# Performance work log

Measured on AMD Instinct MI355X. Metric: run time of the kernel, lower is better.

## Reference

```python
import math
import jax, jax.numpy as jnp
from jax import lax

D_MODEL = 2048
BATCH = 4
SEQ = 2048
DEPTH = 2
DEC_BATCH = 128
DEC_SEQ = 8

MIX_WIDTH = D_MODEL
M_WIDTH = MIX_WIDTH // 2
M_HEADS = 4
M_DK = M_WIDTH // M_HEADS
M_DV = M_WIDTH // M_HEADS
S_WIDTH = MIX_WIDTH - M_WIDTH
S_HEADDIM = 64
S_HEADS = S_WIDTH // S_HEADDIM
S_GROUPS = 2
S_STATE = 128
S_CONV = 4
S_CONV_DIM = S_WIDTH + 2 * S_GROUPS * S_STATE
D_FF = ((8 * D_MODEL) // 3 + 127) // 128 * 128
FFN_CONV = 3
CHUNK = 64
ALPHA = (2 * DEPTH) ** 0.25
BETA = (8 * DEPTH) ** -0.25
LN_EPS = 1e-5
GN_EPS = 1e-6
SPLIT_SIZES = (M_WIDTH, M_WIDTH, M_WIDTH, M_WIDTH, M_HEADS, M_HEADS, S_WIDTH, S_CONV_DIM, S_HEADS)
IN_DIM = M_WIDTH * 4 + M_HEADS * 2 + S_WIDTH + S_CONV_DIM + S_HEADS


def split_columns(u, sizes):
    idx = []
    acc = 0
    for s in sizes[:-1]:
        acc += s
        idx.append(acc)
    return jnp.split(u, idx, axis=-1)


def layer_norm(x, g, b):
    xf = x.astype(jnp.float32)
    mu = jnp.mean(xf, axis=-1, keepdims=True)
    var = jnp.mean(jnp.square(xf - mu), axis=-1, keepdims=True)
    return ((xf - mu) * lax.rsqrt(var + LN_EPS) * g + b).astype(x.dtype)


def causal_dwconv(xp, w, bias):
    K = w.shape[0]
    T = xp.shape[1] - K + 1
    out = xp[:, 0:T] * w[0]
    for j in range(1, K):
        out = out + xp[:, j:j + T] * w[j]
    return out + bias


def chunk_len(T):
    return CHUNK if T % CHUNK == 0 else T


def to_chunks(a, L):
    B, T = a.shape[0], a.shape[1]
    return jnp.moveaxis(a.reshape((B, T // L, L) + a.shape[2:]), 1, 0)


def from_chunks(a):
    nc, B, L = a.shape[0], a.shape[1], a.shape[2]
    return jnp.moveaxis(a, 0, 1).reshape((B, nc * L) + a.shape[3:])


def mlstm_chunk(carry, inp):
    C, n, m = carry
    q, k, v, ig, lf = inp
    L = q.shape[1]
    causal = jnp.tril(jnp.ones((L, L), dtype=bool))[None, :, :, None]
    b = jnp.cumsum(lf, axis=1)
    log_w = jnp.where(causal, b[:, :, None, :] - b[:, None, :, :] + ig[:, None, :, :], -jnp.inf)
    log_inter = b + m[:, None, :]
    m_t = jnp.maximum(log_inter, jnp.max(log_w, axis=2))
    w_intra = jnp.exp(log_w - m_t[:, :, None, :])
    w_inter = jnp.exp(log_inter - m_t)
    s = jnp.einsum('bthd,bshd->btsh', q, k) * w_intra
    num = jnp.einsum('btsh,bshe->bthe', s, v) + w_inter[..., None] * jnp.einsum('bthd,bhde->bthe', q, C)
    den = jnp.sum(s, axis=2) + w_inter * jnp.einsum('bthd,bhd->bth', q, n)
    h = num / jnp.maximum(jnp.abs(den), jnp.exp(-m_t))[..., None]
    m_end = m_t[:, -1]
    w_end = jnp.exp(b[:, -1:, :] - b + ig - m_end[:, None, :])
    decay = jnp.exp(b[:, -1] + m - m_end)
    C_new = decay[..., None, None] * C + jnp.einsum('bsh,bshd,bshe->bhde', w_end, k, v)
    n_new = decay[..., None] * n + jnp.einsum('bsh,bshd->bhd', w_end, k)
    return (C_new, n_new, m_end), h


def mlstm_mixer(q, k, v, o_pre, i_pre, f_pre, b_i, b_f, norm_w, C0, n0, m0):
    f32 = jnp.float32
    B, T = q.shape[0], q.shape[1]
    q = q.reshape(B, T, M_HEADS, M_DK).astype(f32)
    k = k.reshape(B, T, M_HEADS, M_DK).astype(f32) * (M_DK ** -0.5)
    v = v.reshape(B, T, M_HEADS, M_DV).astype(f32)
    ig = (i_pre + b_i).astype(f32)
    lf = jax.nn.log_sigmoid((f_pre + b_f).astype(f32))
    L = chunk_len(T)
    xs = (to_chunks(q, L), to_chunks(k, L), to_chunks(v, L), to_chunks(ig, L), to_chunks(lf, L))
    (C, n, m), h = lax.scan(mlstm_chunk, (C0.astype(f32), n0.astype(f32), m0.astype(f32)), xs)
    h = from_chunks(h)
    mu = jnp.mean(h, axis=-1, keepdims=True)
    var = jnp.mean(jnp.square(h - mu), axis=-1, keepdims=True)
    hn = ((h - mu) * lax.rsqrt(var + GN_EPS)).reshape(B, T, M_WIDTH) * norm_w.astype(f32)
    out = hn * jax.nn.sigmoid(o_pre.astype(f32))
    return out, C, n, m


def ssd_chunk(S, inp):
    xs, dt, a, Bm, Cm = inp
    L = xs.shape[1]
    causal = jnp.tril(jnp.ones((L, L), dtype=bool))[None, :, :, None, None]
    b = jnp.cumsum(a, axis=1)
    decay = jnp.exp(jnp.where(causal, b[:, :, None] - b[:, None], -jnp.inf))
    cb = jnp.einsum('btgn,bsgn->btsg', Cm, Bm)
    mw = cb[..., None] * decay * dt[:, None]
    y = jnp.einsum('btsgh,bsghp->btghp', mw, xs) + jnp.exp(b)[..., None] * jnp.einsum('btgn,bghpn->btghp', Cm, S)
    w_end = jnp.exp(b[:, -1:] - b) * dt
    S_new = jnp.exp(b[:, -1])[..., None, None] * S + jnp.einsum('bsgh,bsgn,bsghp->bghpn', w_end, Bm, xs)
    return S_new, y


def ssd_mixer(z, xbc, dt_pre, conv_w, conv_b, dt_bias, A_log, D_skip, norm_w, S0, conv0):
    f32 = jnp.float32
    B, T = z.shape[0], z.shape[1]
    HG = S_HEADS // S_GROUPS
    xp = jnp.concatenate([conv0.astype(xbc.dtype), xbc], axis=1)
    conv_new = xp[:, -(S_CONV - 1):]
    xbc = jax.nn.silu(causal_dwconv(xp, conv_w, conv_b)).astype(f32)
    xs, Bm, Cm = jnp.split(xbc, [S_WIDTH, S_WIDTH + S_GROUPS * S_STATE], axis=-1)
    xs = xs.reshape(B, T, S_GROUPS, HG, S_HEADDIM)
    Bm = Bm.reshape(B, T, S_GROUPS, S_STATE)
    Cm = Cm.reshape(B, T, S_GROUPS, S_STATE)
    dt = jax.nn.softplus(dt_pre.astype(f32) + dt_bias.astype(f32)).reshape(B, T, S_GROUPS, HG)
    A = -jnp.exp(A_log.astype(f32)).reshape(S_GROUPS, HG)
    a = dt * A
    L = chunk_len(T)
    S0 = S0.astype(f32).reshape(B, S_GROUPS, HG, S_HEADDIM, S_STATE)
    inp = (to_chunks(xs, L), to_chunks(dt, L), to_chunks(a, L), to_chunks(Bm, L), to_chunks(Cm, L))
    S, y = lax.scan(ssd_chunk, S0, inp)
    y = from_chunks(y) + D_skip.astype(f32).reshape(S_GROUPS, HG)[..., None] * xs
    g = (y.reshape(B, T, S_WIDTH) * jax.nn.silu(z.astype(f32))).reshape(B, T, S_GROUPS, S_WIDTH // S_GROUPS)
    g = g * lax.rsqrt(jnp.mean(jnp.square(g), axis=-1, keepdims=True) + GN_EPS)
    out = g.reshape(B, T, S_WIDTH) * norm_w.astype(f32)
    return out, S.reshape(B, S_HEADS, S_HEADDIM, S_STATE), conv_new


def conv_ffn(x, w_up, conv_w, conv_b, w_down, buf):
    up = x @ w_up
    xp = jnp.concatenate([buf.astype(up.dtype), up], axis=1)
    buf_new = xp[:, -(FFN_CONV - 1):]
    c = causal_dwconv(xp, conv_w, conv_b)
    g, val = jnp.split(c, 2, axis=-1)
    return (jax.nn.silu(g) * val) @ w_down, buf_new


def layer(x, st, p):
    C0, n0, m0, S0, sconv0, fconv0 = st
    (w_in, b_i, b_f, m_norm_w, s_conv_w, s_conv_b, dt_bias, A_log, D_skip, s_norm_w, w_out,
     ln1_g, ln1_b, w_up, f_conv_w, f_conv_b, w_down, ln2_g, ln2_b) = p
    u = x @ w_in
    q, k, v, o_pre, i_pre, f_pre, z, xbc, dt_pre = split_columns(u, SPLIT_SIZES)
    h_m, C, n, m = mlstm_mixer(q, k, v, o_pre, i_pre, f_pre, b_i, b_f, m_norm_w, C0, n0, m0)
    h_s, S, sconv = ssd_mixer(z, xbc, dt_pre, s_conv_w, s_conv_b, dt_bias, A_log, D_skip, s_norm_w, S0, sconv0)
    mix = jnp.concatenate([h_m, h_s], axis=-1).astype(x.dtype) @ w_out
    x = layer_norm(ALPHA * x + mix, ln1_g, ln1_b)
    f, fconv = conv_ffn(x, w_up, f_conv_w, f_conv_b, w_down, fconv0)
    x = layer_norm(ALPHA * x + f, ln2_g, ln2_b)
    return x, (C, n, m, S, sconv, fconv)


def trunk(x, states, params):
    new = [[] for _ in states]
    for l in range(DEPTH):
        st_l = tuple(s[l] for s in states)
        p_l = tuple(w[l] for w in params)
        x, ns = layer(x, st_l, p_l)
        for j in range(len(ns)):
            new[j].append(ns[j])
    return x, tuple(jnp.stack(a, axis=0) for a in new)


def setup_inputs(seed: int = 0) -> dict:
    key = jax.random.key(seed)
    ks = iter(jax.random.split(key, 40))
    f32 = jnp.float32

    def nrm(shape, scale):
        return scale * jax.random.normal(next(ks), shape, f32)

    x_prompt = nrm((BATCH, SEQ, D_MODEL), 1.0)
    x_sample = nrm((DEC_BATCH, DEC_SEQ, D_MODEL), 1.0)
    state_mlstm_C = nrm((DEPTH, DEC_BATCH, M_HEADS, M_DK, M_DV), 0.5)
    state_mlstm_n = nrm((DEPTH, DEC_BATCH, M_HEADS, M_DK), 0.5)
    state_mlstm_m = nrm((DEPTH, DEC_BATCH, M_HEADS), 1.0)
    state_ssm = nrm((DEPTH, DEC_BATCH, S_HEADS, S_HEADDIM, S_STATE), 0.5)
    state_ssm_conv = nrm((DEPTH, DEC_BATCH, S_CONV - 1, S_CONV_DIM), 1.0)
    state_ffn_conv = nrm((DEPTH, DEC_BATCH, FFN_CONV - 1, 2 * D_FF), 1.0)
    w_in = nrm((DEPTH, D_MODEL, IN_DIM), D_MODEL ** -0.5)
    mlstm_b_i = nrm((DEPTH, M_HEADS), 0.1)
    mlstm_b_f = jnp.linspace(3.0, 6.0, M_HEADS, dtype=f32)[None, :] + nrm((DEPTH, M_HEADS), 0.1)
    mlstm_norm_w = 1.0 + nrm((DEPTH, M_WIDTH), 0.02)
    ssm_conv_w = nrm((DEPTH, S_CONV, S_CONV_DIM), S_CONV ** -0.5)
    ssm_conv_b = nrm((DEPTH, S_CONV_DIM), 0.02)
    dt0 = jnp.exp(jax.random.uniform(next(ks), (DEPTH, S_HEADS), f32, math.log(1e-3), math.log(1e-1)))
    ssm_dt_bias = dt0 + jnp.log(-jnp.expm1(-dt0))
    ssm_A_log = jnp.log(jax.random.uniform(next(ks), (DEPTH, S_HEADS), f32, 1.0, 16.0))
    ssm_D = 1.0 + nrm((DEPTH, S_HEADS), 0.1)
    ssm_norm_w = 1.0 + nrm((DEPTH, S_WIDTH), 0.02)
    w_out = nrm((DEPTH, MIX_WIDTH, D_MODEL), BETA * MIX_WIDTH ** -0.5)
    ln1_g = 1.0 + nrm((DEPTH, D_MODEL), 0.02)
    ln1_b = nrm((DEPTH, D_MODEL), 0.02)
    ffn_w_up = nrm((DEPTH, D_MODEL, 2 * D_FF), D_MODEL ** -0.5)
    ffn_conv_w = nrm((DEPTH, FFN_CONV, 2 * D_FF), FFN_CONV ** -0.5)
    ffn_conv_b = nrm((DEPTH, 2 * D_FF), 0.02)
    ffn_w_down = nrm((DEPTH, D_FF, D_MODEL), BETA * D_FF ** -0.5)
    ln2_g = 1.0 + nrm((DEPTH, D_MODEL), 0.02)
    ln2_b = nrm((DEPTH, D_MODEL), 0.02)
    return {'x_prompt': x_prompt, 'x_sample': x_sample,
            'state_mlstm_C': state_mlstm_C, 'state_mlstm_n': state_mlstm_n, 'state_mlstm_m': state_mlstm_m,
            'state_ssm': state_ssm, 'state_ssm_conv': state_ssm_conv, 'state_ffn_conv': state_ffn_conv,
            'w_in': w_in, 'mlstm_b_i': mlstm_b_i, 'mlstm_b_f': mlstm_b_f, 'mlstm_norm_w': mlstm_norm_w,
            'ssm_conv_w': ssm_conv_w, 'ssm_conv_b': ssm_conv_b, 'ssm_dt_bias': ssm_dt_bias,
# ... rest of the reference not shown
```

## Files before the change

### kernel.hip

```cpp
#include <hip/hip_runtime.h>
#include <hip/hip_cooperative_groups.h>
#include <cstdio>
namespace cg = cooperative_groups;

#ifndef MK_MULTI
#define MK_MULTI 0
#endif
#ifndef PROBE_REP
#define PROBE_REP -99
#endif
#ifndef PROBE_SYNCS
#define PROBE_SYNCS 0
#endif

#define DEV __device__ __forceinline__
#define LAS __attribute__((address_space(3)))
typedef unsigned short bf16_t;
typedef short bf16x8 __attribute__((ext_vector_type(8)));
typedef float f32x4 __attribute__((ext_vector_type(4)));
typedef float f32x2 __attribute__((ext_vector_type(2)));
typedef unsigned u32x4 __attribute__((ext_vector_type(4)));
typedef unsigned u32x2 __attribute__((ext_vector_type(2)));

constexpr int D = 2048, NPR = 8192, NSM = 1024, NTOK = 9216, INP = 6912, IN_DIM = 6680, DFF = 5504, DFF2 = 11008;
// ... 17 lines not shown
constexpr size_t O_SSC = O_SS + (size_t)2 * 128 * 16 * 64 * 128;
constexpr size_t O_SFC = O_SSC + (size_t)2 * 128 * 3 * 1536;

constexpr size_t WS_WIN = 0;
constexpr size_t WS_WOUT = WS_WIN + (size_t)2 * INP * D * 2;
constexpr size_t WS_WUP = WS_WOUT + (size_t)2 * D * D * 2;
constexpr size_t WS_WDN = WS_WUP + (size_t)2 * DFF2 * D * 2;
constexpr size_t WS_XB = WS_WDN + (size_t)2 * D * DFF * 2;
constexpr size_t WS_XF = WS_XB + (size_t)NTOK * D * 2;
constexpr size_t WS_XBC = WS_XF;
constexpr size_t WS_U = WS_XF + (size_t)NTOK * D * 4;
constexpr size_t WS_MIXIN = WS_U + (size_t)NTOK * INP * 2;
constexpr size_t WS_MIXF = WS_MIXIN + (size_t)NTOK * D * 2;
constexpr size_t WS_UP = WS_MIXF + (size_t)NTOK * D * 4;
constexpr size_t WS_ACT = WS_UP + (size_t)NTOK * DFF2 * 2;
constexpr size_t WS_PART = WS_ACT + (size_t)NTOK * DFF * 2;
constexpr size_t WS_SMALL = WS_PART + (size_t)8 * NSM * D * 4;
constexpr size_t WS_DBUF = WS_UP;
constexpr size_t WS_SBUF = WS_UP + (size_t)512 * 65536 * 4;
constexpr size_t WS_CT = WS_ACT;
constexpr size_t WS_ST = WS_ACT + (size_t)512 * 65536 * 2;
static_assert(WS_SBUF + (size_t)2048 * 8192 * 4 <= WS_ACT, "alias");
static_assert(WS_ST + (size_t)2048 * 8192 * 2 <= WS_PART, "alias");
constexpr size_t WS_NLOC = WS_SMALL;
constexpr size_t WS_NST = WS_NLOC + (size_t)512 * 256 * 4;
constexpr size_t WS_GSTAT = WS_NST + (size_t)512 * 256 * 4;
constexpr size_t WS_MST = WS_GSTAT + 4096;
constexpr size_t WS_SBSUM = WS_MST + 4096;
constexpr size_t WS_BAR = WS_SBSUM + 8192;
constexpr size_t WS_END = WS_BAR + 16384;

struct P {
    const float* x_prompt; const float* x_sample; const float* st_C; const float* st_n; const float* st_m; const float* st_ssm; const float* st_sconv; const float* st_fconv;
    const float* w_in; const float* b_i; const float* b_f; const float* m_norm_w; const float* s_conv_w; const float* s_conv_b; const float* dt_bias; const float* A_log; const float* D_skip;
    const float* s_norm_w; const float* w_out; const float* ln1_g; const float* ln1_b; const float* w_up; const float* f_conv_w; const float* f_conv_b; const float* w_down; const float* ln2_g; const float* ln2_b;
    float* out; unsigned char* ws; int ph_lo, ph_hi;
};

DEV float bf2f(bf16_t v) { return __uint_as_float(((unsigned)v) << 16); }
DEV bf16_t f2bf(float f) { unsigned u = __float_as_uint(f); u += 0x7FFFu + ((u >> 16) & 1u); return (bf16_t)(u >> 16); }
DEV unsigned pk2(float lo, float hi) { return (unsigned)f2bf(lo) | ((unsigned)f2bf(hi) << 16); }
DEV float bflo(unsigned w) { return __uint_as_float(w << 16); }
DEV float bfhi(unsigned w) { return __uint_as_float(w & 0xffff0000u); }
DEV float sigmoidf_(float x) { return __builtin_amdgcn_rcpf(1.0f + __expf(-x)); }
DEV float siluf_(float x) { return x * sigmoidf_(x); }
DEV float softplusf_(float x) { return fmaxf(x, 0.f) + log1pf(expf(-fabsf(x))); }
DEV float logsigf_(float x) { return fminf(x, 0.f) - log1pf(expf(-fabsf(x))); }
DEV float wave_sum(float v) {
#pragma unroll
    for (int o = 32; o >= 1; o >>= 1) v += __shfl_xor(v, o);
    return v; }
DEV float wave_max(float v) {
#pragma unroll
    for (int o = 32; o >= 1; o >>= 1) v = fmaxf(v, __shfl_xor(v, o));
    return v; }
DEV float wave_incl_sum(float v, int lane) {
#pragma unroll
    for (int o = 1; o < 64; o <<= 1) { float t = __shfl_up(v, o); if (lane >= o) v += t; }
    return v; }
DEV float wave_incl_max(float v, int lane) {
#pragma unroll
    for (int o = 1; o < 64; o <<= 1) { float t = __shfl_up(v, o); if (lane >= o) v = fmaxf(v, t); }
    return v; }
DEV f32x4 mfma16(bf16x8 a, bf16x8 b, f32x4 c) { return __builtin_amdgcn_mfma_f32_16x16x32_bf16(a, b, c, 0, 0, 0); }
DEV void unpack8(uint4 x, float (&f)[8]) { f[0] = bflo(x.x); f[1] = bfhi(x.x); f[2] = bflo(x.y); f[3] = bfhi(x.y); f[4] = bflo(x.z); f[5] = bfhi(x.z); f[6] = bflo(x.w); f[7] = bfhi(x.w); }

typedef short s16x4 __attribute__((ext_vector_type(4)));
DEV bf16x8 tr_frag(const bf16_t* T, int pitch, int krow0, int col0, int lane) {
    const int g = lane >> 4, q = (lane & 15) >> 2, pl = lane & 3;
    const bf16_t* a0 = T + (krow0 + 8 * g + q) * pitch + col0 + 4 * pl;
    const s16x4 lo = __builtin_amdgcn_ds_read_tr16_b64_v4i16((LAS s16x4*)a0);
    const s16x4 hi = __builtin_amdgcn_ds_read_tr16_b64_v4i16((LAS s16x4*)(a0 + 4 * pitch));
    return (bf16x8){lo[0], lo[1], lo[2], lo[3], hi[0], hi[1], hi[2], hi[3]};
}

namespace pg8 {
constexpr int BM = 256, BK = 64, HALF = 128, HTB = HALF * BK * 2, STAGE_BYTES = 8 * HTB, NXCD = 8, WGM = 8;
DEV int lds_byte(int r, int c) { const int st = (r >> 4) * 2 + (c >> 5), rr = r & 15, cc = c & 31, ob = rr * 64 + cc * 2; return st * 1024 + (ob ^ (((ob >> 9) & 1) << 5)); }
DEV void stage_rc(int b, int& R, int& C) { const int st = b / 1024, sb = b % 1024, swz = sb ^ (((sb >> 9) & 1) << 5); R = (st >> 1) * 16 + swz / 64; C = (st & 1) * 32 + (swz % 64) / 2; }
DEV int perm32(int rho) { const int n = rho >> 4, i = rho & 15; return 8 * (i >> 2) + 4 * n + (i & 3); }
struct Unit { int pm, pn, k0, nt, ks; };
struct Gemm { const bf16_t* A; const bf16_t* Bt; int M, N, K; };
struct StaticOrder {
    int nM, nN, nwg, G, c, ntk;
    DEV void init(int M, int N, int K, int G_, int c_) { nM = M / BM; nN = N / BM; nwg = nM * nN; G = G_; c = c_; ntk = K / BK; }
    DEV bool next(int i, Unit& u) const {
        u.pm = 0; u.pn = 0; u.k0 = 0; u.nt = 4; u.ks = -1;
        const long L = (long)i * G + c; if (L >= nwg) return false;
        int wgid = (int)L; { const int q = nwg / NXCD, r = nwg % NXCD, xcd = wgid % NXCD, off = wgid / NXCD; wgid = (xcd < r ? xcd * (q + 1) : r * (q + 1) + (xcd - r) * q) + off; }
        const int nig = WGM * nN, gid = wgid / nig, fm = gid * WGM, gsz = (nM - fm) < WGM ? (nM - fm) : WGM;
        u.pm = fm + ((wgid % nig) % gsz); u.pn = (wgid % nig) / gsz; u.k0 = 0; u.nt = ntk; u.ks = -1; return true;
    }
};
struct TailSplitOrder {
    StaticOrder so; int c, ntk;
    DEV void init(int K, int c_) { so.init(NPR, D, K, 256, c_); c = c_; ntk = K / BK; }
    DEV bool next(int i, Unit& u) const {
        u.pm = 0; u.pn = 0; u.k0 = 0; u.nt = 4; u.ks = -1;
        if (i == 0) return so.next(0, u);
        if (i > 1) return false;
        const int tt = c >> 3, ks = c & 7; u.pm = 32 + (tt >> 3); u.pn = tt & 7; u.ks = ks;
        const int pairs = ntk >> 1, base = pairs >> 3, rem = pairs & 7;
        const int p0 = ks * base + (ks < rem ? ks : rem), np = base + (ks < rem ? 1 : 0);
        u.k0 = p0 * 128; u.nt = np * 2; return true;
    }
};
DEV unsigned cvt_pk_bf16(float lo, float hi) { unsigned r; asm volatile("v_cvt_pk_bf16_f32 %0, %1, %2" : "=v"(r) : "v"(lo), "v"(hi)); return r; }
struct EpiF32 {
    static constexpr bool PERM = false;
    float* C; int ldc; float* part;
    DEV void operator()(const f32x4 (&acc)[2][2][4][2], const Unit& u, int wr, int wc, int fr, int fq) const {
        const int row0 = u.pm * BM + wr * 64 + fr, col0 = u.pn * BM + wc * 32 + 4 * fq;
        float* Cb = u.ks < 0 ? C : part + (size_t)u.ks * NSM * D - (size_t)NPR * ldc;
#pragma unroll
        for (int ai = 0; ai < 2; ++ai)
#pragma unroll
            for (int m = 0; m < 4; ++m) { float* rowp = Cb + (size_t)(row0 + ai * HALF + m * 16) * ldc + col0;
#pragma unroll
                for (int bj = 0; bj < 2; ++bj)
#pragma unroll
                    for (int n = 0; n < 2; ++n) *(f32x4*)(rowp + bj * HALF + n * 16) = acc[ai][bj][m][n]; }
    }
};
struct EpiBf16 {
    static constexpr bool PERM = true;
    bf16_t* O; int ldc; float* part;
    DEV void operator()(const f32x4 (&acc)[2][2][4][2], const Unit& u, int wr, int wc, int fr, int fq) const {
        const int row0 = u.pm * BM + wr * 64 + fr; const int col0 = u.pn * BM + wc * 32 + 8 * fq;
        if (u.ks >= 0) {
            bf16_t* pb = (bf16_t*)part + (size_t)u.ks * NSM * ldc + (size_t)(row0 - NPR) * ldc + col0;
#pragma unroll
            for (int ai = 0; ai < 2; ++ai)
#pragma unroll
                for (int m = 0; m < 4; ++m)
#pragma unroll
                    for (int bj = 0; bj < 2; ++bj) { const f32x4 v0 = acc[ai][bj][m][0], v1 = acc[ai][bj][m][1];
                        u32x4 w; w.x = cvt_pk_bf16(v0[0], v0[1]); w.y = cvt_pk_bf16(v0[2], v0[3]); w.z = cvt_pk_bf16(v1[0], v1[1]); w.w = cvt_pk_bf16(v1[2], v1[3]);
                        *(u32x4*)(pb + (size_t)(ai * HALF + m * 16) * ldc + bj * HALF) = w; }
            return;
        }
#pragma unroll
        for (int ai = 0; ai < 2; ++ai)
#pragma unroll
            for (int m = 0; m < 4; ++m) { bf16_t* rowp = O + (size_t)(row0 + ai * HALF + m * 16) * ldc + col0;
#pragma unroll
                for (int bj = 0; bj < 2; ++bj) { const f32x4 v0 = acc[ai][bj][m][0], v1 = acc[ai][bj][m][1];
                    u32x4 w; w.x = cvt_pk_bf16(v0[0], v0[1]); w.y = cvt_pk_bf16(v0[2], v0[3]); w.z = cvt_pk_bf16(v1[0], v1[1]); w.w = cvt_pk_bf16(v1[2], v1[3]);
                    *(u32x4*)(rowp + bj * HALF) = w; } }
    }
};

template <class Epi, class Sched>
DEV void gemm_phase(LAS unsigned char* lds, const Gemm g, const Sched& S, const Epi& E) {
    int tid_ = threadIdx.x; asm volatile("" : "+v"(tid_)); const int tid = tid_, wid = __builtin_amdgcn_readfirstlane(tid >> 6), lane = tid & 63, wr = wid >> 2, wc = wid & 3, fr = lane & 15, fq = lane >> 4;
    const int K = g.K;
    unsigned voffA[2], voffB[2];
#pragma unroll
    for (int i = 0; i < 2; ++i) { int R, C; stage_rc(tid * 16 + i * 8192, R, C); const int Rb = Epi::PERM ? ((R & ~31) + perm32(R & 31)) : R;
        voffA[i] = (unsigned)(R * K + C) * 2u; voffB[i] = (unsigned)(Rb * K + C) * 2u; }
    const size_t kstep = (size_t)(BK * 2);
    const size_t hstep = (size_t)HALF * K * 2;
    const size_t tstep = 2 * hstep;
    const unsigned ldsw = (unsigned)wid * 1024u;
    const int aoff = lds_byte(wr * 64 + fr, fq * 8), boff = lds_byte(wc * 32 + fr, fq * 8);
#define PG8_SA(b, h) (((b) * 2 + (h)) * HTB)
#define PG8_SB(b, h) ((4 + (b) * 2 + (h)) * HTB)
#define PG8_STAGE(bufoff, gbase, voff) do { _Pragma("unroll") for (int _i = 0; _i < 2; ++_i) \
        __builtin_amdgcn_global_load_lds((const unsigned*)((const char*)(gbase) + (voff)[_i]), (LAS unsigned*)(lds + (bufoff) + ldsw + _i * 8192), 16, 0, 0); } while (0)
#define PG8_LDA(dst, b, h) do { _Pragma("unroll") for (int m = 0; m < 4; ++m) _Pragma("unroll") for (int k = 0; k < 2; ++k) dst[m][k] = *(const LAS bf16x8*)(lds + PG8_SA(b, h) + aoff + m * 2048 + k * 1024); } while (0)
#define PG8_LDB(dst, b, h) do { _Pragma("unroll") for (int n = 0; n < 2; ++n) _Pragma("unroll") for (int k = 0; k < 2; ++k) dst[n][k] = *(const LAS bf16x8*)(lds + PG8_SB(b, h) + boff + n * 2048 + k * 1024); } while (0)
#define PG8_MMA(ai, bj, At, Bt) do { __builtin_amdgcn_s_setprio(1); _Pragma("unroll") for (int m = 0; m < 4; ++m) _Pragma("unroll") for (int n = 0; n < 2; ++n) _Pragma("unroll") for (int k = 0; k < 2; ++k) \
        acc[ai][bj][m][n] = __builtin_amdgcn_mfma_f32_16x16x32_bf16(Bt[n][k], At[m][k], acc[ai][bj][m][n], 0, 0, 0); __builtin_amdgcn_s_setprio(0); } while (0)
#define PG8_WAIT_V(n) asm volatile("s_waitcnt vmcnt(" #n ")" ::: "memory")
#define PG8_WAIT_L(n) asm volatile("s_waitcnt lgkmcnt(" #n ")" ::: "memory")
#define PG8_BAR __builtin_amdgcn_s_barrier()
#define PG8_SCHED __builtin_amdgcn_sched_barrier(0)
    Unit cur, nxt; int ui = 0;
    if (!S.next(0, cur)) return;
    f32x4 acc[2][2][4][2];
#pragma unroll
    for (int a = 0; a < 2; ++a)
#pragma unroll
        for (int b = 0; b < 2; ++b)
#pragma unroll
            for (int m = 0; m < 4; ++m)
#pragma unroll
                for (int n = 0; n < 2; ++n) acc[a][b][m][n] = (f32x4){0.f, 0.f, 0.f, 0.f};
// ... 816 lines not shown
            f32x4 o0 = s0 * dA, o1 = s1 * dA;
#pragma unroll
            for (int s = 0; s < 8; ++s) {
                const float xv = s < 4 ? xw0[s & 3] : xw1[s & 3];
                const f32x4 bm0 = *(const f32x4*)(Bmf + s * 128 + n0), bm1 = *(const f32x4*)(Bmf + s * 128 + n0 + 4);
                o0 += bm0 * xv; o1 += bm1 * xv;
            }
            __builtin_nontemporal_store(o0, (f32x4*)(So + pp * 128 + n0)); __builtin_nontemporal_store(o1, (f32x4*)(So + pp * 128 + n0 + 4));
        }
        asm volatile("" ::: "memory");
    }
    const float dsk = p.D_skip[l * 16 + head];
    float gts[4][4];
#pragma unroll
    for (int j = 0; j < 4; ++j) {
        const int t = (fq & 1) * 4 + j;
        const float eb = expf(bsh[w * 8 + t]);
        float ssq = 0.f;
#pragma unroll
        for (int nt = 0; nt < 4; ++nt) {
            const int hp = 64 * w + 16 * nt + fr;
            float y = eb * acc[nt][j] + dsk * xs[t * 512 + hp];
#pragma unroll
            for (int s = 0; s < 8; ++s) y += MW[(w * 8 + t) * 8 + s] * xs[s * 512 + hp];
            const float z = bf2f(U[(size_t)t * INP + UZ + g * 512 + hp]);
            const float gt = y * siluf_(z);
            gts[nt][j] = gt; ssq += gt * gt;
        }
        ssq += __shfl_xor(ssq, 1); ssq += __shfl_xor(ssq, 2); ssq += __shfl_xor(ssq, 4); ssq += __shfl_xor(ssq, 8);
        if (fr == 0 && fq < 2) red[t * 8 + w] = ssq;
    }
    __syncthreads();
    if (tid < 8) { float s = 0.f;
#pragma unroll
        for (int i = 0; i < 8; ++i) s += red[tid * 8 + i];
        stat[tid] = rsqrtf(s * (1.0f / 512.0f) + 1e-6f); }
    __syncthreads();
    if (fq < 2) {
        bf16_t* MX = (bf16_t*)(p.ws + WS_MIXIN);
#pragma unroll
        for (int j = 0; j < 4; ++j) {
            const int t = fq * 4 + j;
#pragma unroll
            for (int nt = 0; nt < 4; ++nt) {
                const int ch = g * 512 + 64 * w + 16 * nt + fr;
                MX[(size_t)(r0 + t) * D + 1024 + ch] = f2bf(gts[nt][j] * stat[t] * p.s_norm_w[l * 1024 + ch]);
            }
        }
    }
    __syncthreads();
}

DEV void phase_ln(const P& p, int l, int which) {
    int tid_ = threadIdx.x; asm volatile("" : "+v"(tid_));
    const int lane = tid_ & 63, w = tid_ >> 6;
    const float* gam = (which ? p.ln2_g : p.ln1_g) + l * D; const float* bet = (which ? p.ln2_b : p.ln1_b) + l * D;
    const bf16_t* mix = (const bf16_t*)(p.ws + WS_MIXF);
    bf16_t* xb = (bf16_t*)(p.ws + WS_XB);
    const bool lastp = (l == 1 && which == 1), split = (gridDim.x == 256);
    for (int r = blockIdx.x * 8 + w; r < NTOK; r += gridDim.x * 8) {
        f32x4 y[8]; float s = 0.f;
#pragma unroll
        for (int i = 0; i < 8; ++i) { const int cidx = i * 256 + lane * 4;
            f32x4 xv, mv;
            { const uint2 t = *(const uint2*)(xb + (size_t)r * D + cidx); xv = (f32x4){bflo(t.x), bfhi(t.x), bflo(t.y), bfhi(t.y)}; }
            if (split && r >= NPR) { const bf16_t* pp = (const bf16_t*)(p.ws + WS_PART) + (size_t)(r - NPR) * D + cidx; mv = (f32x4){0.f, 0.f, 0.f, 0.f};
#pragma unroll
                for (int k = 0; k < 8; ++k) { const uint2 t = *(const uint2*)(pp + (size_t)k * NSM * D); mv += (f32x4){bflo(t.x), bfhi(t.x), bflo(t.y), bfhi(t.y)}; } }
            else { const uint2 t = *(const uint2*)(mix + (size_t)r * D + cidx); mv = (f32x4){bflo(t.x), bfhi(t.x), bflo(t.y), bfhi(t.y)}; }
            y[i] = xv * ALPHA + mv; s += (y[i][0] + y[i][1]) + (y[i][2] + y[i][3]); }
        const float mu = wave_sum(s) * (1.0f / D);
        float q = 0.f;
#pragma unroll
        for (int i = 0; i < 8; ++i) { y[i] = y[i] - mu; q += (y[i][0] * y[i][0] + y[i][1] * y[i][1]) + (y[i][2] * y[i][2] + y[i][3] * y[i][3]); }
        const float rs = rsqrtf(wave_sum(q) * (1.0f / D) + 1e-5f);
#pragma unroll
        for (int i = 0; i < 8; ++i) { const int cidx = i * 256 + lane * 4;
            const f32x4 o = y[i] * rs * *(const f32x4*)(gam + cidx) + *(const f32x4*)(bet + cidx);
            if (lastp) *(f32x4*)(p.out + (size_t)r * D + cidx) = o;
            else { u32x2 wv; wv.x = pk2(o[0], o[1]); wv.y = pk2(o[2], o[3]); *(u32x2*)(xb + (size_t)r * D + cidx) = wv; } }
    }
}

DEV void phase_ffn_gate(const P& p, int l) {
    const bf16_t* up = (const bf16_t*)(p.ws + WS_UP); bf16_t* act = (bf16_t*)(p.ws + WS_ACT);
    const float* fw = p.f_conv_w + (size_t)l * 3 * DFF2; const float* fb = p.f_conv_b + (size_t)l * DFF2;
    const int total = (NTOK / 8) * (DFF / 8);
    int tid_ = threadIdx.x; asm volatile("" : "+v"(tid_));
    for (int it = blockIdx.x * NTHR + tid_; it < total; it += gridDim.x * NTHR) {
        const int rb = it / (DFF / 8), j8 = (it % (DFF / 8)) * 8, r0 = rb * 8;
        const bool smp = r0 >= NPR; const int t0 = smp ? 0 : (r0 & 2047); const int sb = (r0 - NPR) >> 3;
        float wg[3][8], wv[3][8], bg[8], bv[8];
#pragma unroll
        for (int k = 0; k < 3; ++k) {
            const f32x4 a0 = *(const f32x4*)(fw + k * DFF2 + j8), a1 = *(const f32x4*)(fw + k * DFF2 + j8 + 4), c0 = *(const f32x4*)(fw + k * DFF2 + DFF + j8), c1 = *(const f32x4*)(fw + k * DFF2 + DFF + j8 + 4);
#pragma unroll
            for (int i = 0; i < 4; ++i) { wg[k][i] = a0[i]; wg[k][4 + i] = a1[i]; wv[k][i] = c0[i]; wv[k][4 + i] = c1[i]; }
        }
        { const f32x4 a0 = *(const f32x4*)(fb + j8), a1 = *(const f32x4*)(fb + j8 + 4), c0 = *(const f32x4*)(fb + DFF + j8), c1 = *(const f32x4*)(fb + DFF + j8 + 4);
#pragma unroll
          for (int i = 0; i < 4; ++i) { bg[i] = a0[i]; bg[4 + i] = a1[i]; bv[i] = c0[i]; bv[4 + i] = c1[i]; } }
        float g0[8], g1[8], v0[8], v1[8];
        if (t0 > 0) {
            unpack8(*(const uint4*)(up + (size_t)(r0 - 2) * DFF2 + j8), g0); unpack8(*(const uint4*)(up + (size_t)(r0 - 2) * DFF2 + DFF + j8), v0);
            unpack8(*(const uint4*)(up + (size_t)(r0 - 1) * DFF2 + j8), g1); unpack8(*(const uint4*)(up + (size_t)(r0 - 1) * DFF2 + DFF + j8), v1);
        } else if (smp) {
            const float* bp = p.st_fconv + (size_t)(l * 128 + sb) * 2 * DFF2;
            const f32x4 a0 = *(const f32x4*)(bp + j8), a1 = *(const f32x4*)(bp + j8 + 4), c0 = *(const f32x4*)(bp + DFF + j8), c1 = *(const f32x4*)(bp + DFF + j8 + 4);
            const f32x4 d0 = *(const f32x4*)(bp + DFF2 + j8), d1 = *(const f32x4*)(bp + DFF2 + j8 + 4), e0 = *(const f32x4*)(bp + DFF2 + DFF + j8), e1 = *(const f32x4*)(bp + DFF2 + DFF + j8 + 4);
#pragma unroll
            for (int i = 0; i < 4; ++i) { g0[i] = a0[i]; g0[4 + i] = a1[i]; v0[i] = c0[i]; v0[4 + i] = c1[i]; g1[i] = d0[i]; g1[4 + i] = d1[i]; v1[i] = e0[i]; v1[4 + i] = e1[i]; }
        } else {
#pragma unroll
            for (int i = 0; i < 8; ++i) { g0[i] = 0.f; g1[i] = 0.f; v0[i] = 0.f; v1[i] = 0.f; }
        }
#pragma unroll
        for (int rr = 0; rr < 8; ++rr) {
            float g2[8], v2[8];
            unpack8(*(const uint4*)(up + (size_t)(r0 + rr) * DFF2 + j8), g2); unpack8(*(const uint4*)(up + (size_t)(r0 + rr) * DFF2 + DFF + j8), v2);
            float o[8];
#pragma unroll
            for (int i = 0; i < 8; ++i) {
                const float ag = bg[i] + wg[0][i] * g0[i] + wg[1][i] * g1[i] + wg[2][i] * g2[i];
                const float av = bv[i] + wv[0][i] * v0[i] + wv[1][i] * v1[i] + wv[2][i] * v2[i];
                o[i] = ag * __builtin_amdgcn_rcpf(1.0f + __expf(-ag)) * av;
                g0[i] = g1[i]; g1[i] = g2[i]; v0[i] = v1[i]; v1[i] = v2[i];
            }
            u32x4 wv4; wv4.x = pk2(o[0], o[1]); wv4.y = pk2(o[2], o[3]); wv4.z = pk2(o[4], o[5]); wv4.w = pk2(o[6], o[7]);
            *(u32x4*)(act + (size_t)(r0 + rr) * DFF + j8) = wv4;
        }
    }
    const int tot2 = 132 * 2 * (DFF2 / 8);
    for (int it = blockIdx.x * NTHR + tid_; it < tot2; it += gridDim.x * NTHR) {
        const int c8 = (it % (DFF2 / 8)) * 8, rr = it / (DFF2 / 8), j = rr & 1, sq = rr >> 1;
        float* o; size_t row;
        if (sq < 4) { o = p.out + O_PFC + ((size_t)(l * 4 + sq) * 2 + j) * DFF2 + c8; row = (size_t)sq * 2048 + 2046 + j; }
        else { const int b = sq - 4; o = p.out + O_SFC + ((size_t)(l * 128 + b) * 2 + j) * DFF2 + c8; row = (size_t)NPR + b * 8 + 6 + j; }
        float xf[8]; unpack8(*(const uint4*)(up + row * DFF2 + c8), xf);
        *(f32x4*)o = (f32x4){xf[0], xf[1], xf[2], xf[3]}; *(f32x4*)(o + 4) = (f32x4){xf[4], xf[5], xf[6], xf[7]};
    }
}


#define XB_TMO      128
#define XB_XCNT(j)  (256  + 64 * (j))
#define XB_XSUB(j)  (1280 + 64 * (j))
#define XB_XGEN(j)  (2304 + 64 * (j))
#define XB_TOP      3328
#define XB_TOPGEN   3392
#define XCD_BAR_WORDS 3456
#define XB_SPIN_CAP (1u << 20)
DEV unsigned xb_ld(unsigned* p)              { return __hip_atomic_load(p, __ATOMIC_RELAXED, __HIP_MEMORY_SCOPE_AGENT); }
DEV unsigned xb_add(unsigned* p, unsigned v) { return __hip_atomic_fetch_add(p, v, __ATOMIC_RELAXED, __HIP_MEMORY_SCOPE_AGENT); }
DEV unsigned xb_xcc_id() { return (unsigned)__builtin_amdgcn_s_getreg((3 << 11) | 20) & 0xFu; }
#define XB_SPIN(cond, bar) do { unsigned _sp = 0; while (cond) { __builtin_amdgcn_s_sleep(1); \
    if ((++_sp & 255u) == 0u) { if (xb_ld(&(bar)[XB_TMO])) break; if (_sp > XB_SPIN_CAP) { atomicAdd(&(bar)[XB_TMO], 1u); break; } } } } while (0)
struct XcdBarrier { unsigned* bar; unsigned x; volatile LAS unsigned* st; };
DEV XcdBarrier xcd_barrier_post(unsigned* bar, volatile LAS unsigned* st) {
    XcdBarrier b; b.bar = bar; b.x = xb_xcc_id(); b.st = st;
    if (threadIdx.x == 0) (void)xb_add(&bar[XB_XCNT(b.x)], 1u);
    return b;
}
DEV void xcd_barrier_complete(unsigned* bar, unsigned x, unsigned& nloc, unsigned& nx) {
    const unsigned G = gridDim.x * gridDim.y * gridDim.z;
    unsigned sum, cnt, mine, sp = 0u;
    for (;;) {
        sum = 0u; cnt = 0u; mine = 0u;
#pragma unroll
        for (unsigned j = 0; j < 16; ++j) { const unsigned c = xb_ld(&bar[XB_XCNT(j)]); sum += c; cnt += (c > 0u) ? 1u : 0u; mine = (j == x) ? c : mine; }
        if (sum == G) break;
        __builtin_amdgcn_s_sleep(1);
        if ((++sp & 255u) == 0u) { if (xb_ld(&bar[XB_TMO])) break; if (sp > XB_SPIN_CAP) { atomicAdd(&bar[XB_TMO], 1u); break; } }
    }
    nloc = mine > 0u ? mine : 1u; nx = cnt > 0u ? cnt : 1u;
}
DEV void xcd_barrier(const XcdBarrier& b) {
    asm volatile("s_waitcnt vmcnt(0)" ::: "memory");
    __syncthreads();
    if (threadIdx.x == 0) {
        unsigned* bar = b.bar;
        __builtin_amdgcn_s_waitcnt(0);
        unsigned nloc = b.st[0], nx = b.st[1];
        if (nloc == 0u) { xcd_barrier_complete(bar, b.x, nloc, nx); b.st[0] = nloc; b.st[1] = nx; }
        const unsigned old = xb_add(&bar[XB_XSUB(b.x)], 1u);
        const unsigned gen = old / nloc;
        if (old + 1u == (gen + 1u) * nloc) {
            __builtin_amdgcn_fence(__ATOMIC_RELEASE, "agent");
            asm volatile("s_waitcnt vmcnt(0)" ::: "memory");
            const unsigned og = xb_add(&bar[XB_TOP], 1u);
            const unsigned tg = og / nx;
            if (og + 1u == (tg + 1u) * nx) xb_add(&bar[XB_TOPGEN], 1u);
            else XB_SPIN(xb_ld(&bar[XB_TOPGEN]) == tg, bar);
            __builtin_amdgcn_fence(__ATOMIC_ACQUIRE, "agent");
            xb_add(&bar[XB_XGEN(b.x)], 1u);
            asm volatile("s_waitcnt vmcnt(0)" ::: "memory");
        } else {
            XB_SPIN(xb_ld(&bar[XB_XGEN(b.x)]) == gen, bar);
            __builtin_amdgcn_fence(__ATOMIC_ACQUIRE, "agent");
            asm volatile("s_waitcnt vmcnt(0)" ::: "memory");
        }
    }
    __syncthreads();
}

constexpr int NPHASE = 21;
DEV void run_phase(const P& p, int l, int q, unsigned char* lds) {
    int bid = blockIdx.x, G = gridDim.x; asm volatile("" : "+s"(bid), "+s"(G));
    if (q == 0) {
        pg8::Gemm g{(const bf16_t*)(p.ws + WS_XB), (const bf16_t*)(p.ws + WS_WIN) + (size_t)l * INP * D, NTOK, INP, D};
        pg8::StaticOrder S; S.init(NTOK, INP, D, G, bid);
        pg8::EpiBf16 E{(bf16_t*)(p.ws + WS_U), INP, nullptr};
        pg8::gemm_phase<pg8::EpiBf16, pg8::StaticOrder>((LAS unsigned char*)lds, g, S, E);
    } else if (q == 1) {
        const int par = bid & 1;
#pragma unroll 1
        for (int half = 0; half < 2; ++half) {
            if ((half ^ par) == 0) {
                for (int u = bid; u < 512; u += G) smp_mlstm(p, l, u, lds);
                for (int u = bid; u < 256; u += G) smp_ssd(p, l, u, lds);
            } else {
                for (int u = bid; u < 512; u += G) mlstm_local(p, l, u, lds);
                for (int u = bid; u < 256; u += G) ssd_local(p, l, u, lds);
            }
        }
    } else if (q == 2) {
        for (int u = bid; u < 256; u += G) mlstm_scan(p, l, u, lds);
        for (int u = bid; u < 256; u += G) ssd_scan(p, l, u, lds);
        for (int u = bid; u < 132; u += G) convstate_copy(p, l, u);
    } else if (q == 3) {
        for (int u = bid; u < 512; u += G) mlstm_out(p, l, u, lds);
        for (int u = bid; u < 256; u += G) ssd_out(p, l, u, lds);
    } else if (q == 4) {
        pg8::Gemm g{(const bf16_t*)(p.ws + WS_MIXIN), (const bf16_t*)(p.ws + WS_WOUT) + (size_t)l * D * D, NTOK, D, D};
        pg8::EpiBf16 E{(bf16_t*)(p.ws + WS_MIXF), D, (float*)(p.ws + WS_PART)};
        if (G == 256) { pg8::TailSplitOrder S; S.init(D, bid); pg8::gemm_phase<pg8::EpiBf16, pg8::TailSplitOrder>((LAS unsigned char*)lds, g, S, E); }
        else { pg8::StaticOrder S; S.init(NTOK, D, D, G, bid); pg8::gemm_phase<pg8::EpiBf16, pg8::StaticOrder>((LAS unsigned char*)lds, g, S, E); }
    } else if (q == 5) {
        phase_ln(p, l, 0);
    } else if (q == 6) {
        pg8::Gemm g{(const bf16_t*)(p.ws + WS_XB), (const bf16_t*)(p.ws + WS_WUP) + (size_t)l * DFF2 * D, NTOK, DFF2, D};
        pg8::StaticOrder S; S.init(NTOK, DFF2, D, G, bid);
        pg8::EpiBf16 E{(bf16_t*)(p.ws + WS_UP), DFF2, nullptr};
        pg8::gemm_phase<pg8::EpiBf16, pg8::StaticOrder>((LAS unsigned char*)lds, g, S, E);
        if (l == 0 && G == 256 && bid >= 12) phase_prologue(p, lds, 1, 2, false, bid - 12, 244);
    } else if (q == 7) {
        phase_ffn_gate(p, l);
    } else if (q == 8) {
        pg8::Gemm g{(const bf16_t*)(p.ws + WS_ACT), (const bf16_t*)(p.ws + WS_WDN) + (size_t)l * D * DFF, NTOK, D, DFF};
        pg8::EpiBf16 E{(bf16_t*)(p.ws + WS_MIXF), D, (float*)(p.ws + WS_PART)};
        if (G == 256) { pg8::TailSplitOrder S; S.init(DFF, bid); pg8::gemm_phase<pg8::EpiBf16, pg8::TailSplitOrder>((LAS unsigned char*)lds, g, S, E); }
        else { pg8::StaticOrder S; S.init(NTOK, D, DFF, G, bid); pg8::gemm_phase<pg8::EpiBf16, pg8::StaticOrder>((LAS unsigned char*)lds, g, S, E); }
    } else {
        phase_ln(p, l, 1);
    }
}
#if MK_MULTI
template <int T> __global__ void __launch_bounds__(NTHR, 2) k_unit(P p) {
    extern __shared__ __attribute__((aligned(16))) unsigned char lds[];
    const int l = p.ph_lo; int bid = blockIdx.x, G = gridDim.x;
    if (T == 11) for (int u = bid; u < 512; u += G) smp_mlstm(p, l, u, lds);
    if (T == 12) for (int u = bid; u < 256; u += G) smp_ssd(p, l, u, lds);
    if (T == 13) for (int u = bid; u < 512; u += G) mlstm_local(p, l, u, lds);
    if (T == 14) for (int u = bid; u < 256; u += G) ssd_local(p, l, u, lds);
    if (T == 31) for (int u = bid; u < 512; u += G) mlstm_out(p, l, u, lds);
    if (T == 32) for (int u = bid; u < 256; u += G) ssd_out(p, l, u, lds);
    if (T == 21) for (int u = bid; u < 256; u += G) mlstm_scan(p, l, u, lds);
    if (T == 22) for (int u = bid; u < 256; u += G) ssd_scan(p, l, u, lds);
}
template <int Q> __global__ void __launch_bounds__(NTHR, 2) k_phase(P p) {
    extern __shared__ __attribute__((aligned(16))) unsigned char lds[];
    if (Q < 0) phase_prologue(p, lds, 0, gridDim.x == 256 ? 1 : 2, true, blockIdx.x, gridDim.x); else run_phase(p, p.ph_lo, Q, lds);
}
#else
__global__ void __launch_bounds__(NTHR, 2) mk_fwd(P p) {
    extern __shared__ __attribute__((aligned(16))) unsigned char lds[];
    cg::grid_group grid = cg::this_grid();
    if (p.ph_hi < 0) grid.sync();
    if (threadIdx.x < 4) ((unsigned*)(lds + LDS_BYTES - 16))[threadIdx.x] = 0u;
    __syncthreads();
    (void)xcd_barrier_post((unsigned*)(p.ws + WS_BAR), (volatile LAS unsigned*)(lds + LDS_BYTES - 16));
#define GSYNC() do { XcdBarrier b_; b_.bar = (unsigned*)(p.ws + WS_BAR); b_.x = xb_xcc_id(); b_.st = (volatile LAS unsigned*)(lds + LDS_BYTES - 16); xcd_barrier(b_); } while (0)
    phase_prologue(p, lds, 0, gridDim.x == 256 ? 1 : 2, true, blockIdx.x, gridDim.x);
#pragma unroll 1
    for (int l = 0; l < 2; ++l) {
        GSYNC(); run_phase(p, l, 0, lds);
        GSYNC(); run_phase(p, l, 1, lds);
        GSYNC(); run_phase(p, l, 2, lds);
        GSYNC(); run_phase(p, l, 3, lds);
        GSYNC(); run_phase(p, l, 4, lds);
        GSYNC(); run_phase(p, l, 5, lds);
        GSYNC(); run_phase(p, l, 6, lds);
        GSYNC(); run_phase(p, l, 7, lds);
        GSYNC(); run_phase(p, l, 8, lds);
        GSYNC(); run_phase(p, l, 9, lds);
    }
    for (int i = 0; i < PROBE_SYNCS; ++i) GSYNC();
}
#endif

extern "C" void kernel_launch(void* const* d_in, const int* in_sizes, int n_in, void* d_out, int out_size, void* d_ws, size_t ws_size, hipStream_t stream) {
    static int grid = 0;
    if (grid == 0) {
        if (n_in != 27 || ws_size < WS_END) { fprintf(stderr, "kernel_launch: unexpected n_in %d or ws_size %zu (need %zu)\n", n_in, ws_size, (size_t)WS_END); grid = -1; return; }
        int dev = 0, cus = 0, per_cu = 0;
        hipGetDevice(&dev);
        hipDeviceGetAttribute(&cus, hipDeviceAttributeMultiprocessorCount, dev);
#if MK_MULTI
        const void* fns[11] = {(const void*)k_phase<-1>, (const void*)k_phase<0>, (const void*)k_phase<1>, (const void*)k_phase<2>, (const void*)k_phase<3>, (const void*)k_phase<4>, (const void*)k_phase<5>,
                               (const void*)k_phase<6>, (const void*)k_phase<7>, (const void*)k_phase<8>, (const void*)k_phase<9>};
        for (int i = 0; i < 11; ++i) if (hipFuncSetAttribute(fns[i], hipFuncAttributeMaxDynamicSharedMemorySize, LDS_BYTES) != hipSuccess) { fprintf(stderr, "kernel_launch: hipFuncSetAttribute failed\n"); grid = -1; return; }
#else
        if (hipFuncSetAttribute((const void*)mk_fwd, hipFuncAttributeMaxDynamicSharedMemorySize, LDS_BYTES) != hipSuccess) { fprintf(stderr, "kernel_launch: hipFuncSetAttribute failed\n"); grid = -1; return; }
        hipOccupancyMaxActiveBlocksPerMultiprocessor(&per_cu, (const void*)mk_fwd, NTHR, LDS_BYTES);
        (void)hipGetLastError();
#endif
        (void)per_cu;
        grid = cus * 1;
    }
    if (grid < 0) return;
    P p{};
    const float** pp = (const float**)&p;
    for (int i = 0; i < 27; ++i) pp[i] = (const float*)d_in[i];
    p.out = (float*)d_out; p.ws = (unsigned char*)d_ws;
#if MK_MULTI
    p.ph_lo = 0; p.ph_hi = 0;
    if (PROBE_REP == -1) hipLaunchKernelGGL(k_phase<-1>, dim3(grid), dim3(NTHR), LDS_BYTES, stream, p);
    hipLaunchKernelGGL(k_phase<-1>, dim3(grid), dim3(NTHR), LDS_BYTES, stream, p);
    for (int l = 0; l < 2; ++l) {
        p.ph_lo = l;
        for (int rep = 0; rep < 1 + ((PROBE_REP == 0) || (PROBE_REP == 100 && (0 == 0 || 0 == 4 || 0 == 6 || 0 == 8))); ++rep) hipLaunchKernelGGL(k_phase<0>, dim3(grid), dim3(NTHR), LDS_BYTES, stream, p);
        for (int rep = 0; rep < 1 + ((PROBE_REP == 1) || (PROBE_REP == 100 && (1 == 0 || 1 == 4 || 1 == 6 || 1 == 8))); ++rep) hipLaunchKernelGGL(k_phase<1>, dim3(grid), dim3(NTHR), LDS_BYTES, stream, p);
        for (int rep = 0; rep < 1 + ((PROBE_REP == 2) || (PROBE_REP == 100 && (2 == 0 || 2 == 4 || 2 == 6 || 2 == 8))); ++rep) hipLaunchKernelGGL(k_phase<2>, dim3(grid), dim3(NTHR), LDS_BYTES, stream, p);
        for (int rep = 0; rep < 1 + ((PROBE_REP == 3) || (PROBE_REP == 100 && (3 == 0 || 3 == 4 || 3 == 6 || 3 == 8))); ++rep) hipLaunchKernelGGL(k_phase<3>, dim3(grid), dim3(NTHR), LDS_BYTES, stream, p);
        if (PROBE_REP == 11 || PROBE_REP == 12 || PROBE_REP == 13 || PROBE_REP == 14 || PROBE_REP == 31 || PROBE_REP == 32 || PROBE_REP == 21 || PROBE_REP == 22) {
            hipFuncSetAttribute((const void*)k_unit<PROBE_REP>, hipFuncAttributeMaxDynamicSharedMemorySize, LDS_BYTES);
            hipLaunchKernelGGL(k_unit<PROBE_REP>, dim3(grid), dim3(NTHR), LDS_BYTES, stream, p);
        }
        for (int rep = 0; rep < 1 + ((PROBE_REP == 4) || (PROBE_REP == 100 && (4 == 0 || 4 == 4 || 4 == 6 || 4 == 8))); ++rep) hipLaunchKernelGGL(k_phase<4>, dim3(grid), dim3(NTHR), LDS_BYTES, stream, p);
        for (int rep = 0; rep < 1 + ((PROBE_REP == 5) || (PROBE_REP == 100 && (5 == 0 || 5 == 4 || 5 == 6 || 5 == 8))); ++rep) hipLaunchKernelGGL(k_phase<5>, dim3(grid), dim3(NTHR), LDS_BYTES, stream, p);
        for (int rep = 0; rep < 1 + ((PROBE_REP == 6) || (PROBE_REP == 100 && (6 == 0 || 6 == 4 || 6 == 6 || 6 == 8))); ++rep) hipLaunchKernelGGL(k_phase<6>, dim3(grid), dim3(NTHR), LDS_BYTES, stream, p);
        for (int rep = 0; rep < 1 + ((PROBE_REP == 7) || (PROBE_REP == 100 && (7 == 0 || 7 == 4 || 7 == 6 || 7 == 8))); ++rep) hipLaunchKernelGGL(k_phase<7>, dim3(grid), dim3(NTHR), LDS_BYTES, stream, p);
        for (int rep = 0; rep < 1 + ((PROBE_REP == 8) || (PROBE_REP == 100 && (8 == 0 || 8 == 4 || 8 == 6 || 8 == 8))); ++rep) hipLaunchKernelGGL(k_phase<8>, dim3(grid), dim3(NTHR), LDS_BYTES, stream, p);
        for (int rep = 0; rep < 1 + ((PROBE_REP == 9) || (PROBE_REP == 100 && (9 == 0 || 9 == 4 || 9 == 6 || 9 == 8))); ++rep) hipLaunchKernelGGL(k_phase<9>, dim3(grid), dim3(NTHR), LDS_BYTES, stream, p);
    }
#else
    p.ph_lo = 0; p.ph_hi = NPHASE;
    if (hipMemsetAsync((char*)d_ws + WS_BAR, 0, 16384, stream) != hipSuccess) { fprintf(stderr, "kernel_launch: memset failed\n"); return; }
    void* args[] = {&p};
    hipError_t e = hipLaunchCooperativeKernel((const void*)mk_fwd, dim3(grid), dim3(NTHR), args, LDS_BYTES, stream);
    if (e != hipSuccess) fprintf(stderr, "cooperative launch failed: %s (grid %d)\n", hipGetErrorString(e), grid);
#endif
}
```

Baseline: 2.930 ms.

## Overlap prompt FFN gating with up-projection GEMM tail in layer 1

For layer 1 on a 256-block grid, the FFN up-projection GEMM is split into two phases with a custom tile order. The second phase runs the last few tiles on 12 blocks while the other 244 blocks start the conv/gating work for prompt rows. The sample-row gating and conv-state output then run in a third phase. The aim is to fill the idle blocks during the GEMM's partial last wave, at the cost of one extra grid barrier. It also relies on the prompt gating rows not depending on the tail tiles, which is a risk if those tiles cover prompt rows.

```diff
diff --git a/kernel.hip b/kernel.hip
--- a/kernel.hip
+++ b/kernel.hip
@@ -123,11 +123,12 @@
 struct Unit { int pm, pn, k0, nt, ks; };
 struct Gemm { const bf16_t* A; const bf16_t* Bt; int M, N, K; };
 struct StaticOrder {
-    int nM, nN, nwg, G, c, ntk;
-    DEV void init(int M, int N, int K, int G_, int c_) { nM = M / BM; nN = N / BM; nwg = nM * nN; G = G_; c = c_; ntk = K / BK; }
+    int nM, nN, nwg, G, c, ntk, ioff, imax;
+    DEV void init(int M, int N, int K, int G_, int c_, int ioff_ = 0, int imax_ = 1 << 20) { nM = M / BM; nN = N / BM; nwg = nM * nN; G = G_; c = c_; ntk = K / BK; ioff = ioff_; imax = imax_; }
     DEV bool next(int i, Unit& u) const {
         u.pm = 0; u.pn = 0; u.k0 = 0; u.nt = 4; u.ks = -1;
-        const long L = (long)i * G + c; if (L >= nwg) return false;
+        if (i + ioff >= imax) return false;
+        const long L = (long)(i + ioff) * G + c; if (L >= nwg) return false;
         int wgid = (int)L; { const int q = nwg / NXCD, r = nwg % NXCD, xcd = wgid % NXCD, off = wgid / NXCD; wgid = (xcd < r ? xcd * (q + 1) : r * (q + 1) + (xcd - r) * q) + off; }
         const int nig = WGM * nN, gid = wgid / nig, fm = gid * WGM, gsz = (nM - fm) < WGM ? (nM - fm) : WGM;
         u.pm = fm + ((wgid % nig) % gsz); u.pn = (wgid % nig) / gsz; u.k0 = 0; u.nt = ntk; u.ks = -1; return true;
@@ -144,6 +145,18 @@
         const int pairs = ntk >> 1, base = pairs >> 3, rem = pairs & 7;
         const int p0 = ks * base + (ks < rem ? ks : rem), np = base + (ks < rem ? 1 : 0);
         u.k0 = p0 * 128; u.nt = np * 2; return true;
+    }
+};
+struct UpOrder {
+    int c, ioff, imax;
+    DEV void init(int c_, int ioff_, int imax_) { c = c_; ioff = ioff_; imax = imax_; }
+    DEV bool next(int i, Unit& u) const {
+        u.pm = 0; u.pn = 0; u.k0 = 0; u.nt = D / BK; u.ks = -1;
+        const int r = i + ioff;
+        if (r >= imax || r > 6 || (r == 6 && c >= 12)) return false;
+        const int wgid = r < 6 ? ((r * 256 + c) % NXCD) * 192 + (r * 256 + c) / NXCD : 1536 + c;
+        const int nN = DFF2 / BM, nig = WGM * nN, gid = wgid / nig, fm = gid * WGM, gsz = (36 - fm) < WGM ? (36 - fm) : WGM;
+        u.pm = fm + ((wgid % nig) % gsz); u.pn = (wgid % nig) / gsz; return true;
     }
 };
 DEV unsigned cvt_pk_bf16(float lo, float hi) { unsigned r; asm volatile("v_cvt_pk_bf16_f32 %0, %1, %2" : "=v"(r) : "v"(lo), "v"(hi)); return r; }
@@ -1126,12 +1139,12 @@
     }
 }
 
-DEV void phase_ffn_gate(const P& p, int l) {
+DEV void phase_ffn_gate(const P& p, int l, int part, int b0, int nb) {
     const bf16_t* up = (const bf16_t*)(p.ws + WS_UP); bf16_t* act = (bf16_t*)(p.ws + WS_ACT);
     const float* fw = p.f_conv_w + (size_t)l * 3 * DFF2; const float* fb = p.f_conv_b + (size_t)l * DFF2;
-    const int total = (NTOK / 8) * (DFF / 8);
+    const int lo = part == 2 ? (NPR / 8) * (DFF / 8) : 0, total = part == 1 ? (NPR / 8) * (DFF / 8) : (NTOK / 8) * (DFF / 8);
     int tid_ = threadIdx.x; asm volatile("" : "+v"(tid_));
-    for (int it = blockIdx.x * NTHR + tid_; it < total; it += gridDim.x * NTHR) {
+    for (int it = lo + b0 * NTHR + tid_; it < total; it += nb * NTHR) {
         const int rb = it / (DFF / 8), j8 = (it % (DFF / 8)) * 8, r0 = rb * 8;
         const bool smp = r0 >= NPR; const int t0 = smp ? 0 : (r0 & 2047); const int sb = (r0 - NPR) >> 3;
         float wg[3][8], wv[3][8], bg[8], bv[8];
@@ -1174,8 +1187,8 @@
             *(u32x4*)(act + (size_t)(r0 + rr) * DFF + j8) = wv4;
         }
     }
-    const int tot2 = 132 * 2 * (DFF2 / 8);
-    for (int it = blockIdx.x * NTHR + tid_; it < tot2; it += gridDim.x * NTHR) {
+    const int tot2 = part == 1 ? 0 : 132 * 2 * (DFF2 / 8);
+    for (int it = b0 * NTHR + tid_; it < tot2; it += nb * NTHR) {
         const int c8 = (it % (DFF2 / 8)) * 8, rr = it / (DFF2 / 8), j = rr & 1, sq = rr >> 1;
         float* o; size_t row;
         if (sq < 4) { o = p.out + O_PFC + ((size_t)(l * 4 + sq) * 2 + j) * DFF2 + c8; row = (size_t)sq * 2048 + 2046 + j; }
@@ -1287,8 +1300,15 @@
         pg8::EpiBf16 E{(bf16_t*)(p.ws + WS_UP), DFF2, nullptr};
         pg8::gemm_phase<pg8::EpiBf16, pg8::StaticOrder>((LAS unsigned char*)lds, g, S, E);
         if (l == 0 && G == 256 && bid >= 12) phase_prologue(p, lds, 1, 2, false, bid - 12, 244);
+    } else if (q == 16 || q == 26) {
+        pg8::Gemm g{(const bf16_t*)(p.ws + WS_XB), (const bf16_t*)(p.ws + WS_WUP) + (size_t)l * DFF2 * D, NTOK, DFF2, D};
+        pg8::EpiBf16 E{(bf16_t*)(p.ws + WS_UP), DFF2, nullptr};
+        if (q == 16 || bid < 12) { pg8::UpOrder S; S.init(bid, q == 16 ? 0 : 6, q == 16 ? 6 : 7); pg8::gemm_phase<pg8::EpiBf16, pg8::UpOrder>((LAS unsigned char*)lds, g, S, E); }
+        else phase_ffn_gate(p, l, 1, bid - 12, 244);
+    } else if (q == 17) {
+        phase_ffn_gate(p, l, 2, bid, G);
     } else if (q == 7) {
-        phase_ffn_gate(p, l);
+        phase_ffn_gate(p, l, 0, bid, G);
     } else if (q == 8) {
         pg8::Gemm g{(const bf16_t*)(p.ws + WS_ACT), (const bf16_t*)(p.ws + WS_WDN) + (size_t)l * D * DFF, NTOK, D, DFF};
         pg8::EpiBf16 E{(bf16_t*)(p.ws + WS_MIXF), D, (float*)(p.ws + WS_PART)};
@@ -1333,8 +1353,14 @@
         GSYNC(); run_phase(p, l, 3, lds);
         GSYNC(); run_phase(p, l, 4, lds);
         GSYNC(); run_phase(p, l, 5, lds);
-        GSYNC(); run_phase(p, l, 6, lds);
-        GSYNC(); run_phase(p, l, 7, lds);
+        if (l == 1 && gridDim.x == 256) {
+            GSYNC(); run_phase(p, l, 16, lds);
+            GSYNC(); run_phase(p, l, 26, lds);
+            GSYNC(); run_phase(p, l, 17, lds);
+        } else {
+            GSYNC(); run_phase(p, l, 6, lds);
+            GSYNC(); run_phase(p, l, 7, lds);
+        }
         GSYNC(); run_phase(p, l, 8, lds);
         GSYNC(); run_phase(p, l, 9, lds);
     }
```

After: 2.919 ms. About the same (-0.4%).
